# Optimization experiments

Hardware: AMD Instinct MI355X
Metric: run time of the kernel (lower is better)

## Reference

```python
"""One inference step (DEPTH layers) of a hybrid decoder with parallel gated token mixers.

Per layer (sandwich RMSNorm around every sub-layer, Conformer-style macaron FFNs):
  x = x + 0.5 * RMSNorm_post(SwiGLU_1(RMSNorm_pre(x)))
  h = RMSNorm(x); u = h @ W_in  (single combined projection, columns partitioned as
      [A_b | A_c | A_x | B_x | B_gate | gate_A | gate_B])
      branch A (short gated conv): yA = W_outA( A_b * dwconv3( A_c * A_x ) )
      branch B (Griffin recurrent block): yB = W_outB( gelu(B_gate) * RG-LRU( dwconv4(B_x) ) )
      m = (sigmoid(gate_A) * yA + sigmoid(gate_B) * yB) @ W_o
  x = x + RMSNorm_post(m)
  x = x + 0.5 * RMSNorm_post(SwiGLU_2(RMSNorm_pre(x)))
16 learned meta tokens are prepended to every prompt sequence and dropped from y_prompt.

Inputs:
  x_prompt      (BATCH, SEQ, D_MODEL)
  x_sample      (DEC_BATCH, DEC_SEQ, D_MODEL)
  state_conv_a  (DEPTH, DEC_BATCH, CONV_A_W-1, D_CONV)  last rows of A_c*A_x (conv-A input)
  state_conv_b  (DEPTH, DEC_BATCH, CONV_B_W-1, D_RNN)   last rows of B_x (conv-B input)
  state_rglru   (DEPTH, DEC_BATCH, D_RNN)               RG-LRU hidden state
  meta_tokens   (N_META, D_MODEL), then per-layer weights with leading DEPTH axis.
Output tuple:
  (y_prompt (BATCH, SEQ, D_MODEL),
   y_sample (DEC_BATCH, DEC_SEQ, D_MODEL),
   new_conv_a_prompt (DEPTH, BATCH, CONV_A_W-1, D_CONV),
   new_conv_b_prompt (DEPTH, BATCH, CONV_B_W-1, D_RNN),
   new_rglru_prompt  (DEPTH, BATCH, D_RNN),
   new_conv_a_sample (DEPTH, DEC_BATCH, CONV_A_W-1, D_CONV),
   new_conv_b_sample (DEPTH, DEC_BATCH, CONV_B_W-1, D_RNN),
   new_rglru_sample  (DEPTH, DEC_BATCH, D_RNN))
"""
import jax, jax.numpy as jnp
from jax import lax

D_MODEL = 1024
BATCH = 8
SEQ = 2048
DEPTH = 1
DEC_BATCH = 128
DEC_SEQ = 1

N_META = 16
D_CONV = D_MODEL
CONV_A_W = 3
D_RNN = D_MODEL
N_RNN_HEADS = 16
RNN_HEAD_DIM = D_RNN // N_RNN_HEADS
CONV_B_W = 4
RG_C = 8.0
D_FF = 2816
D_IN = 3 * D_CONV + 2 * D_RNN + 2 * D_MODEL
EPS = 1e-6


def _rmsnorm(x, g):
    xf = x.astype(jnp.float32)
    y = xf * lax.rsqrt(jnp.mean(xf * xf, axis=-1, keepdims=True) + EPS) * g.astype(jnp.float32)
    return y.astype(x.dtype)


def _swiglu(x, w_gate, w_up, w_down):
    return (jax.nn.silu(x @ w_gate) * (x @ w_up)) @ w_down


def _causal_dwconv(x, buf, w):
    T = x.shape[1]
    K = w.shape[0]
    xp = jnp.concatenate([buf.astype(x.dtype), x], axis=1)
    y = xp[:, 0:T] * w[0]
    for k in range(1, K):
        y = y + xp[:, k:k + T] * w[k]
    return y, xp[:, xp.shape[1] - (K - 1):]


def _rglru(x, h0, w_r, b_r, w_i, b_i, lam):
    Bsz, T, _ = x.shape
    xh = x.reshape(Bsz, T, N_RNN_HEADS, RNN_HEAD_DIM)
    r = jax.nn.sigmoid((jnp.einsum('bthi,hij->bthj', xh, w_r).reshape(Bsz, T, D_RNN) + b_r).astype(jnp.float32))
    i = jax.nn.sigmoid((jnp.einsum('bthi,hij->bthj', xh, w_i).reshape(Bsz, T, D_RNN) + b_i).astype(jnp.float32))
    log_a = -RG_C * r * jax.nn.softplus(-lam.astype(jnp.float32))
    a = jnp.exp(log_a)
    u = jnp.sqrt(-jnp.expm1(2.0 * log_a)) * (i * x.astype(jnp.float32))

    def step(h, au):
        a_t, u_t = au
        h = a_t * h + u_t
        return h, h

    h_last, hs = lax.scan(step, h0, (jnp.swapaxes(a, 0, 1), jnp.swapaxes(u, 0, 1)))
    return jnp.swapaxes(hs, 0, 1).astype(x.dtype), h_last


def _mixer(h, buf_a, buf_b, h0, p):
    u = h @ p['w_in']
    idx = [D_CONV, 2 * D_CONV, 3 * D_CONV, 3 * D_CONV + D_RNN,
           3 * D_CONV + 2 * D_RNN, 3 * D_CONV + 2 * D_RNN + D_MODEL]
    a_b, a_c, a_x, b_x, b_gate, g_a, g_b = jnp.split(u, idx, axis=-1)
    conv_a, new_buf_a = _causal_dwconv(a_c * a_x, buf_a, p['conv_a_w'])
    y_a = (a_b * conv_a) @ p['w_out_a']
    conv_b, new_buf_b = _causal_dwconv(b_x, buf_b, p['conv_b_w'])
    conv_b = conv_b + p['conv_b_b']
    rg, h_last = _rglru(conv_b, h0, p['w_rg_r'], p['b_rg_r'], p['w_rg_i'], p['b_rg_i'], p['rg_lambda'])
    y_b = (jax.nn.gelu(b_gate, approximate=True) * rg) @ p['w_out_b']
    merged = jax.nn.sigmoid(g_a) * y_a + jax.nn.sigmoid(g_b) * y_b
    return merged @ p['w_o'], new_buf_a, new_buf_b, h_last


def _layer(x, buf_a, buf_b, h0, p):
    x = x + 0.5 * _rmsnorm(_swiglu(_rmsnorm(x, p['g_ffn1_pre']), p['w_ffn1_gate'], p['w_ffn1_up'], p['w_ffn1_down']), p['g_ffn1_post'])
    m, nba, nbb, hl = _mixer(_rmsnorm(x, p['g_mix_pre']), buf_a, buf_b, h0, p)
    x = x + _rmsnorm(m, p['g_mix_post'])
    x = x + 0.5 * _rmsnorm(_swiglu(_rmsnorm(x, p['g_ffn2_pre']), p['w_ffn2_gate'], p['w_ffn2_up'], p['w_ffn2_down']), p['g_ffn2_post'])
    return x, nba, nbb, hl


def setup_inputs(seed: int = 0) -> dict:
    key = jax.random.key(seed)
    ks = iter(jax.random.split(key, 40))
    f32 = jnp.float32

    def nrm(shape, scale):
        return jax.random.normal(next(ks), shape, f32) * scale

    def gain(shape):
        return 1.0 + 0.05 * jax.random.normal(next(ks), shape, f32)

    L = DEPTH
    ac = jax.random.uniform(next(ks), (L, D_RNN), f32, 0.9, 0.999)
    a0 = ac ** (1.0 / RG_C)
    lam = jnp.log(a0) - jnp.log1p(-a0)
    return {
        'x_prompt': nrm((BATCH, SEQ, D_MODEL), 1.0),
        'x_sample': nrm((DEC_BATCH, DEC_SEQ, D_MODEL), 1.0),
        'state_conv_a': nrm((L, DEC_BATCH, CONV_A_W - 1, D_CONV), 1.0),
        'state_conv_b': nrm((L, DEC_BATCH, CONV_B_W - 1, D_RNN), 1.0),
        'state_rglru': nrm((L, DEC_BATCH, D_RNN), 0.5),
        'meta_tokens': nrm((N_META, D_MODEL), 1.0),
        'g_ffn1_pre': gain((L, D_MODEL)),
        'g_ffn1_post': gain((L, D_MODEL)),
        'w_ffn1_gate': nrm((L, D_MODEL, D_FF), D_MODEL ** -0.5),
        'w_ffn1_up': nrm((L, D_MODEL, D_FF), D_MODEL ** -0.5),
        'w_ffn1_down': nrm((L, D_FF, D_MODEL), D_FF ** -0.5),
        'g_mix_pre': gain((L, D_MODEL)),
        'g_mix_post': gain((L, D_MODEL)),
        'w_in': nrm((L, D_MODEL, D_IN), D_MODEL ** -0.5),
        'conv_a_w': nrm((L, CONV_A_W, D_CONV), CONV_A_W ** -0.5),
        'w_out_a': nrm((L, D_CONV, D_MODEL), D_CONV ** -0.5),
        'conv_b_w': nrm((L, CONV_B_W, D_RNN), CONV_B_W ** -0.5),
        'conv_b_b': nrm((L, D_RNN), 0.02),
        'w_rg_r': nrm((L, N_RNN_HEADS, RNN_HEAD_DIM, RNN_HEAD_DIM), RNN_HEAD_DIM ** -0.5),
        'b_rg_r': nrm((L, D_RNN), 0.02),
        'w_rg_i': nrm((L, N_RNN_HEADS, RNN_HEAD_DIM, RNN_HEAD_DIM), RNN_HEAD_DIM ** -0.5),
        'b_rg_i': nrm((L, D_RNN), 0.02),
        'rg_lambda': lam,
        'w_out_b': nrm((L, D_RNN, D_MODEL), D_RNN ** -0.5),
        'w_o': nrm((L, D_MODEL, D_MODEL), D_MODEL ** -0.5),
        'g_ffn2_pre': gain((L, D_MODEL)),
        'g_ffn2_post': gain((L, D_MODEL)),
        'w_ffn2_gate': nrm((L, D_MODEL, D_FF), D_MODEL ** -0.5),
        'w_ffn2_up': nrm((L, D_MODEL, D_FF), D_MODEL ** -0.5),
        'w_ffn2_down': nrm((L, D_FF, D_MODEL), D_FF ** -0.5),
    }


def reference(x_prompt, x_sample, state_conv_a, state_conv_b, state_rglru, meta_tokens,
              g_ffn1_pre, g_ffn1_post, w_ffn1_gate, w_ffn1_up, w_ffn1_down,
              g_mix_pre, g_mix_post, w_in, conv_a_w, w_out_a, conv_b_w, conv_b_b,
              w_rg_r, b_rg_r, w_rg_i, b_rg_i, rg_lambda, w_out_b, w_o,
              g_ffn2_pre, g_ffn2_post, w_ffn2_gate, w_ffn2_up, w_ffn2_down):
    Bp = x_prompt.shape[0]
    meta = jnp.broadcast_to(meta_tokens.astype(x_prompt.dtype)[None], (Bp, N_META, D_MODEL))
    xp = jnp.concatenate([meta, x_prompt], axis=1)
    xs = x_sample
    pa, pb, ph, sa, sb, sh = [], [], [], [], [], []
    for l in range(DEPTH):
        p = {
            'g_ffn1_pre': g_ffn1_pre[l], 'g_ffn1_post': g_ffn1_post[l],
            'w_ffn1_gate': w_ffn1_gate[l], 'w_ffn1_up': w_ffn1_up[l], 'w_ffn1_down': w_ffn1_down[l],
            'g_mix_pre': g_mix_pre[l], 'g_mix_post': g_mix_post[l], 'w_in': w_in[l],
            'conv_a_w': conv_a_w[l], 'w_out_a': w_out_a[l], 'conv_b_w': conv_b_w[l], 'conv_b_b': conv_b_b[l],
            'w_rg_r': w_rg_r[l], 'b_rg_r': b_rg_r[l], 'w_rg_i': w_rg_i[l], 'b_rg_i': b_rg_i[l],
            'rg_lambda': rg_lambda[l], 'w_out_b': w_out_b[l], 'w_o': w_o[l],
            'g_ffn2_pre': g_ffn2_pre[l], 'g_ffn2_post': g_ffn2_post[l],
            'w_ffn2_gate': w_ffn2_gate[l], 'w_ffn2_up': w_ffn2_up[l], 'w_ffn2_down': w_ffn2_down[l],
        }
        za = jnp.zeros((Bp, CONV_A_W - 1, D_CONV), xp.dtype)
        zb = jnp.zeros((Bp, CONV_B_W - 1, D_RNN), xp.dtype)
        zh = jnp.zeros((Bp, D_RNN), jnp.float32)
        xp, nba, nbb, nh = _layer(xp, za, zb, zh, p)
        pa.append(nba.astype(state_conv_a.dtype))
        pb.append(nbb.astype(state_conv_b.dtype))
        ph.append(nh.astype(state_rglru.dtype))
        xs, nba, nbb, nh = _layer(xs, state_conv_a[l], state_conv_b[l], state_rglru[l].astype(jnp.float32), p)
        sa.append(nba.astype(state_conv_a.dtype))
        sb.append(nbb.astype(state_conv_b.dtype))
        sh.append(nh.astype(state_rglru.dtype))
    y_prompt = xp[:, N_META:]
    y_sample = xs
    return (y_prompt, y_sample, jnp.stack(pa), jnp.stack(pb), jnp.stack(ph), jnp.stack(sa), jnp.stack(sb), jnp.stack(sh))
```

## Files before the change

kernel.hip:

```cpp
#include <hip/hip_runtime.h>
#include <hip/hip_cooperative_groups.h>
#include <cstdio>
namespace cg = cooperative_groups;

#ifndef REP_MASK
#define REP_MASK 0
#endif
#ifndef SINGLE_LAUNCH
#define SINGLE_LAUNCH 1
#endif

#define LAS __attribute__((address_space(3)))
typedef unsigned short bf16_t;
typedef short bf16x8 __attribute__((ext_vector_type(8)));
typedef float f32x4 __attribute__((ext_vector_type(4)));
typedef unsigned u32x4 __attribute__((ext_vector_type(4)));
typedef unsigned u32x2 __attribute__((ext_vector_type(2)));

constexpr int D = 1024, DFF = 2816, DIN = 7168;
constexpr int NB = 8, SEQ = 2048, NMETA = 16, TP = SEQ + NMETA;
constexpr int MP = NB * TP;
constexpr int NS = 128;
constexpr int M = MP + NS;
constexpr int CHUNK = 48, NCH = TP / CHUNK;
constexpr float EPS = 1e-6f;

constexpr size_t O_YP = 0, O_YS = 16777216, O_CAP = O_YS + 131072, O_CBP = O_CAP + 16384, O_RGP = O_CBP + 24576,
                 O_CAS = O_RGP + 8192, O_CBS = O_CAS + 262144, O_RGS = O_CBS + 393216;

constexpr size_t SLOT = (size_t)M * D;
constexpr size_t SB = SLOT * 2;
constexpr size_t WS_U = 0;
constexpr size_t WS_ACT = 0;
constexpr size_t WS_Y = 3 * SB;
constexpr size_t WS_PY = 4 * SB;
constexpr int MAINR = 64 * 256;
constexpr size_t WS_WGU = 5 * SB;
constexpr size_t WS_WD = WS_WGU + (size_t)5632 * 1024 * 2;
constexpr size_t WS_H = 6 * SB;
constexpr size_t WS_WIN = 7 * SB;
constexpr size_t WS_POAB = WS_WIN;
constexpr size_t WS_WOAB = WS_WIN + (size_t)7168 * 1024 * 2;
constexpr size_t WS_WO = WS_WOAB + (size_t)2 * 1024 * 1024 * 2;
constexpr size_t WS_WRG = WS_WO + (size_t)1024 * 1024 * 2;
constexpr size_t WS_SUMM = WS_WRG + (size_t)2 * 16 * 64 * 64 * 2;
constexpr size_t WS_SC = WS_SUMM + (size_t)NB * NCH * D * 2 * 4;
constexpr size_t WS_LC = WS_SC + 98304;
constexpr size_t WS_BAR = WS_SC + 131072;
constexpr size_t WS_END = WS_BAR + 16384;
static_assert(WS_END <= (size_t)256 * 1024 * 1024, "workspace");

struct Params { const float* in[30]; float* out; unsigned char* ws; };

__device__ __forceinline__ unsigned cvt_pk_bf16(float lo, float hi) { unsigned r; asm volatile("v_cvt_pk_bf16_f32 %0, %1, %2" : "=v"(r) : "v"(lo), "v"(hi)); return r; }
__device__ __forceinline__ bf16_t f2bf(float f) { return (bf16_t)(cvt_pk_bf16(f, 0.f) & 0xffffu); }
__device__ __forceinline__ float bf2f(bf16_t b) { return __uint_as_float(((unsigned)b) << 16); }
__device__ __forceinline__ float bflo(unsigned w) { return __uint_as_float(w << 16); }
__device__ __forceinline__ float bfhi(unsigned w) { return __uint_as_float(w & 0xffff0000u); }
__device__ __forceinline__ float sigm(float x) { return __builtin_amdgcn_rcpf(1.0f + __expf(-x)); }
__device__ __forceinline__ float gelu_tanh(float x) { const float t = 1.5957691216057308f * (x + 0.044715f * x * x * x); return x * sigm(t); }
__device__ __forceinline__ float wave_sum(float v, int lane) {
#pragma unroll
    for (int o = 32; o >= 1; o >>= 1) v += __int_as_float(__builtin_amdgcn_ds_bpermute((lane ^ o) << 2, __float_as_int(v)));
    return v;
}
__device__ __forceinline__ const float* x0row(const Params& p, int r) {
    if (r >= MP) return p.in[1] + (size_t)(r - MP) * D;
    const int b = r / TP, t = r - b * TP;
    if (t < NMETA) return p.in[5] + (size_t)t * D;
    return p.in[0] + ((size_t)b * SEQ + (t - NMETA)) * D;
}

namespace pg8 {
constexpr int BM = 256, BK = 64, HALF = 128, HTB = HALF * BK * 2, STAGE_BYTES = 8 * HTB, NXCD = 8, WGM = 8;
__host__ __device__ __forceinline__ int lds_byte(int r, int c) { const int st = (r >> 4) * 2 + (c >> 5), rr = r & 15, cc = c & 31, ob = rr * 64 + cc * 2; return st * 1024 + (ob ^ (((ob >> 9) & 1) << 5)); }
__host__ __device__ __forceinline__ void stage_rc(int b, int& R, int& C) { const int st = b / 1024, sb = b % 1024, swz = sb ^ (((sb >> 9) & 1) << 5); R = (st >> 1) * 16 + swz / 64; C = (st & 1) * 32 + (swz % 64) / 2; }
__host__ __device__ __forceinline__ int perm32(int rho) { const int n = rho >> 4, i = rho & 15; return 8 * (i >> 2) + 4 * n + (i & 3); }

struct Unit { int pm, pn, z, k0, nk, part; };
struct Gemm { const bf16_t* A; const bf16_t* Bt; int M, N, K; size_t zA, zB; };

struct StaticOrder {
    int nM, nN, nwg, G, c, ntf;
    __device__ void init(int M_, int N_, int K_, int G_, int c_) { nM = M_ / BM; nN = N_ / BM; nwg = nM * nN; G = G_; c = c_; ntf = K_ / BK; }
    __device__ bool map(long L, Unit& u) const {
        if (L >= nwg) return false;
        int wgid = (int)L; { const int q = nwg / NXCD, r = nwg % NXCD, xcd = wgid % NXCD, off = wgid / NXCD; wgid = (xcd < r ? xcd * (q + 1) : r * (q + 1) + (xcd - r) * q) + off; }
        const int nig = WGM * nN, gid = wgid / nig, fm = gid * WGM, gsz = (nM - fm) < WGM ? (nM - fm) : WGM;
        u.pm = fm + ((wgid % nig) % gsz); u.pn = (wgid % nig) / gsz; u.z = 0; u.k0 = 0; u.nk = ntf; u.part = -1; return true;
    }
    __device__ bool next(int i, Unit& u) const { return map((long)i * G + c, u); }
};
struct SplitOrder : StaticOrder {
    int nsplit, nkm;
    __device__ void init(int N_, int K_, int G_, int c_, int nsplit_, int nkm_) { StaticOrder::init(64 * BM, N_, K_, G_, c_); nsplit = nsplit_; nkm = nkm_; }
    __device__ bool next(int i, Unit& u) const {
        const long L = (long)i * G + c; bool ok;
        if (L < nwg) ok = map(L, u);
        else { const int L2 = (int)(L - nwg); ok = L2 < nN * nsplit; const int ks = L2 / nN; u.pm = 64; u.pn = L2 - ks * nN; u.k0 = ks * nkm; u.nk = nkm; u.part = ks; }
        u.z = u.pn >> 2; u.pn &= 3; return ok;
    }
};
// ... 319 lines not shown
        if (g < 2) {
#pragma unroll
            for (int tt = 0; tt < 16; ++tt) xn[tt] = bx0[(r0 + 16 + tt) * D + c];
        }
#pragma unroll
        for (int tt = 0; tt < 16; ++tt) { const float x = bf2f(xr[tt]); const float cb = w0 * xm3 + w1 * xm2 + w2 * xm1 + w3 * x + cbias; xm3 = xm2; xm2 = xm1; xm1 = x;
            cbT[tt * 72 + lane] = f2bf(cb); xu[tt * 68 + lane] = cb; }
        __builtin_amdgcn_wave_barrier();
        const bf16x8 a0 = *(const LAS bf16x8*)(cbT + fr * 72 + fq * 8), a1 = *(const LAS bf16x8*)(cbT + fr * 72 + 32 + fq * 8);
        f32x4 accR[4], accI[4];
#pragma unroll
        for (int nt = 0; nt < 4; ++nt) {
            const bf16x8 r0w = *(const LAS bf16x8*)(wq + nt * 2304), r1w = *(const LAS bf16x8*)(wq + nt * 2304 + 64);
            const bf16x8 i0w = *(const LAS bf16x8*)(wq + 9216 + nt * 2304), i1w = *(const LAS bf16x8*)(wq + 9216 + nt * 2304 + 64);
            accR[nt] = __builtin_amdgcn_mfma_f32_16x16x32_bf16(a0, r0w, (f32x4){0.f, 0.f, 0.f, 0.f}, 0, 0, 0);
            accR[nt] = __builtin_amdgcn_mfma_f32_16x16x32_bf16(a1, r1w, accR[nt], 0, 0, 0);
            accI[nt] = __builtin_amdgcn_mfma_f32_16x16x32_bf16(a0, i0w, (f32x4){0.f, 0.f, 0.f, 0.f}, 0, 0, 0);
            accI[nt] = __builtin_amdgcn_mfma_f32_16x16x32_bf16(a1, i1w, accI[nt], 0, 0, 0);
        }
#pragma unroll
        for (int nt = 0; nt < 4; ++nt)
#pragma unroll
            for (int i = 0; i < 4; ++i) { const int idx = (fq * 4 + i) * 68 + nt * 16 + fr; const float x = xu[idx];
                const float r = sigm(accR[nt][i] + brv[nt]), ig = sigm(accI[nt][i] + biv[nt]);
                const float la = lcv[nt] * r; const float a = __expf(la);
                const float z2 = 2.0f * la;
                const float m2s = -z2 * (1.0f + z2 * (0.5f + z2 * (0.16666667f + z2 * (0.041666668f + z2 * (0.0083333338f + z2 * 0.0013888889f)))));
                const float m2 = z2 > -0.25f ? m2s : 1.0f - a * a;
                xu[idx] = __builtin_amdgcn_sqrtf(m2) * ig * x; aS[idx] = a; }
        __builtin_amdgcn_wave_barrier();
#pragma unroll
        for (int tt = 0; tt < 16; ++tt) { const float a = aS[tt * 68 + lane], uu = xu[tt * 68 + lane]; hh = a * hh + uu; ap *= a;
            const float gl = gelu_tanh(bf2f(gr[tt]));
            if (!dry) bg0[(r0 + tt) * D + c] = f2bf(gl * hh);
            pp0[(r0 + tt) * D + c] = f2bf(gl * ap); }
        __builtin_amdgcn_wave_barrier();
        if (g < 2) {
#pragma unroll
            for (int tt = 0; tt < 16; ++tt) xr[tt] = xn[tt];
        }
    }
    *(float2*)(summ + (((size_t)b * NCH + j) * D + c) * 2) = make_float2(ap, hh);
    if (j == NCH - 1) { p.out[O_CBP + ((size_t)b * 3 + 0) * D + c] = xm3; p.out[O_CBP + ((size_t)b * 3 + 1) * D + c] = xm2; p.out[O_CBP + ((size_t)b * 3 + 2) * D + c] = xm1; }
}
__device__ __forceinline__ void sample_item(const Params& p, int k, int h, LAS unsigned char* wl, const LAS unsigned char* wlds, int lane) {
    bf16_t* U = (bf16_t*)(p.ws + WS_U);
    const int c = h * 64 + lane, fr = lane & 15, fq = lane >> 4;
    const size_t row0 = (size_t)MP + (size_t)k * 16; const int s0 = k * 16;
    const bf16_t* bx0 = U + 3 * SLOT + row0 * D; bf16_t* bg0 = U + 1 * SLOT + row0 * D;
    const LAS unsigned char* wq = wlds + fr * 144 + fq * 16;
    float brv[4], biv[4], lcv[4];
#pragma unroll
    for (int nt = 0; nt < 4; ++nt) { const int ch = h * 64 + nt * 16 + fr; brv[nt] = p.in[19][ch]; biv[nt] = p.in[21][ch]; lcv[nt] = ((const float*)(p.ws + WS_LC))[ch]; }
    const float w0 = p.in[16][c], w1 = p.in[16][D + c], w2 = p.in[16][2 * D + c], w3 = p.in[16][3 * D + c], cbias = p.in[17][c];
    LAS unsigned short* cbT = (LAS unsigned short*)wl;
    LAS float* xu = (LAS float*)(wl + 2304);
    LAS float* aS = (LAS float*)(wl + 2304 + 4352);
    const float* sb = p.in[3] + (size_t)s0 * 3 * D + c;
#pragma unroll
    for (int tt = 0; tt < 16; ++tt) {
        const float x = bf2f(bx0[tt * D + c]); const float t0 = sb[(tt * 3 + 0) * D], t1 = sb[(tt * 3 + 1) * D], t2 = sb[(tt * 3 + 2) * D];
        const float cb = w0 * t0 + w1 * t1 + w2 * t2 + w3 * x + cbias;
        float* ob = p.out + O_CBS + ((size_t)(s0 + tt) * 3) * D + c; ob[0] = t1; ob[D] = t2; ob[2 * D] = x;
        cbT[tt * 72 + lane] = f2bf(cb); xu[tt * 68 + lane] = cb;
    }
    __builtin_amdgcn_wave_barrier();
    const bf16x8 a0 = *(const LAS bf16x8*)(cbT + fr * 72 + fq * 8), a1 = *(const LAS bf16x8*)(cbT + fr * 72 + 32 + fq * 8);
    f32x4 accR[4], accI[4];
#pragma unroll
    for (int nt = 0; nt < 4; ++nt) {
        const bf16x8 r0w = *(const LAS bf16x8*)(wq + nt * 2304), r1w = *(const LAS bf16x8*)(wq + nt * 2304 + 64);
        const bf16x8 i0w = *(const LAS bf16x8*)(wq + 9216 + nt * 2304), i1w = *(const LAS bf16x8*)(wq + 9216 + nt * 2304 + 64);
        accR[nt] = __builtin_amdgcn_mfma_f32_16x16x32_bf16(a0, r0w, (f32x4){0.f, 0.f, 0.f, 0.f}, 0, 0, 0);
        accR[nt] = __builtin_amdgcn_mfma_f32_16x16x32_bf16(a1, r1w, accR[nt], 0, 0, 0);
        accI[nt] = __builtin_amdgcn_mfma_f32_16x16x32_bf16(a0, i0w, (f32x4){0.f, 0.f, 0.f, 0.f}, 0, 0, 0);
        accI[nt] = __builtin_amdgcn_mfma_f32_16x16x32_bf16(a1, i1w, accI[nt], 0, 0, 0);
    }
#pragma unroll
    for (int nt = 0; nt < 4; ++nt)
#pragma unroll
        for (int i = 0; i < 4; ++i) { const int idx = (fq * 4 + i) * 68 + nt * 16 + fr; const float x = xu[idx];
            const float r = sigm(accR[nt][i] + brv[nt]), ig = sigm(accI[nt][i] + biv[nt]);
            const float la = lcv[nt] * r; const float a = __expf(la);
            const float z2 = 2.0f * la;
            const float m2s = -z2 * (1.0f + z2 * (0.5f + z2 * (0.16666667f + z2 * (0.041666668f + z2 * (0.0083333338f + z2 * 0.0013888889f)))));
            const float m2 = z2 > -0.25f ? m2s : 1.0f - a * a;
            xu[idx] = __builtin_amdgcn_sqrtf(m2) * ig * x; aS[idx] = a; }
    __builtin_amdgcn_wave_barrier();
#pragma unroll
    for (int tt = 0; tt < 16; ++tt) {
        const float hn = aS[tt * 68 + lane] * p.in[4][(size_t)(s0 + tt) * D + c] + xu[tt * 68 + lane];
        p.out[O_RGS + (size_t)(s0 + tt) * D + c] = hn;
        bg0[tt * D + c] = f2bf(gelu_tanh(bf2f(bg0[tt * D + c])) * hn);
    }
    __builtin_amdgcn_wave_barrier();
}
__device__ __forceinline__ void scan_phase(const Params& p, LAS unsigned char* lds, int tid, bool dry) {
    const int wid = __builtin_amdgcn_readfirstlane(tid >> 6), lane = tid & 63;
    LAS unsigned char* wl = lds + wid * WL_BYTES;
    LAS unsigned char* wlds = lds + 8 * WL_BYTES;
    const int h = blockIdx.x & 15;
    {
        const bf16_t* wt = (const bf16_t*)(p.ws + WS_WRG);
#pragma unroll
        for (int q = 0; q < 2; ++q) { const int e = tid + q * 512, g = e >> 9, jrow = (e >> 3) & 63, pc = e & 7;
            *(LAS u32x4*)(wlds + g * 9216 + jrow * 144 + pc * 16) = *(const u32x4*)(wt + (size_t)g * 65536 + (size_t)(h * 64 + jrow) * 64 + pc * 8); }
    }
    __syncthreads();
    const int nbh = gridDim.x >> 4;
    for (int it = (blockIdx.x >> 4) * 8 + wid; it < NB * NCH; it += nbh * 8) scan_item(p, it / NCH, it % NCH, h, wl, wlds, lane, dry);
    if (!dry && wid < 2 && (int)(blockIdx.x >> 4) >= nbh - 4) {
        const int k = ((int)(blockIdx.x >> 4) - (nbh - 4)) * 2 + wid;
        if (k < NS / 16) sample_item(p, k, h, wl, wlds, lane);
    }
    __syncthreads();
}
__device__ __forceinline__ void fix_phase(const Params& p, LAS unsigned char* lds, int tid, bool dry) {
    bf16_t* zb = (bf16_t*)(p.ws + WS_U) + 1 * SLOT; const bf16_t* pp = (const bf16_t*)p.out;
    const float* summ = (const float*)(p.ws + WS_SUMM);
    LAS float* cs = (LAS float*)lds;
    for (int it = blockIdx.x; it < NB * (NCH - 1); it += gridDim.x) {
        const int b = it / (NCH - 1), j = it % (NCH - 1) + 1;
#pragma unroll
        for (int cq = 0; cq < 2; ++cq) {
            const int c = tid + cq * 512; const float* sp = summ + ((size_t)b * NCH * D + c) * 2; float hh = 0.f;
            for (int i0 = 0; i0 < j; i0 += 16) {
                float va[16], vh[16];
#pragma unroll
                for (int k = 0; k < 16; ++k) { if (i0 + k < j) { const float2 v = *(const float2*)(sp + (size_t)(i0 + k) * D * 2); va[k] = v.x; vh[k] = v.y; } else { va[k] = 1.f; vh[k] = 0.f; } }
#pragma unroll
                for (int k = 0; k < 16; ++k) hh = va[k] * hh + vh[k];
            }
            cs[c] = hh;
            if (j == NCH - 1) { const float2 v = *(const float2*)(sp + (size_t)j * D * 2); p.out[O_RGP + (size_t)b * D + c] = v.x * hh + v.y; }
        }
        __syncthreads();
        const size_t row0 = (size_t)b * TP + (size_t)j * CHUNK;
#pragma unroll 4
        for (int q = 0; q < CHUNK * 128 / 512; ++q) {
            const int e = tid + q * 512, tt = e >> 7, vc = e & 127; const size_t o = (row0 + tt) * D + vc * 8;
            const u32x4 zq = *(const u32x4*)(zb + o), pq = *(const u32x4*)(pp + o);
            const f32x4 c0 = *(const LAS f32x4*)(cs + vc * 8), c1 = *(const LAS f32x4*)(cs + vc * 8 + 4);
            u32x4 w;
            w.x = cvt_pk_bf16(bflo(zq.x) + bflo(pq.x) * c0[0], bfhi(zq.x) + bfhi(pq.x) * c0[1]); w.y = cvt_pk_bf16(bflo(zq.y) + bflo(pq.y) * c0[2], bfhi(zq.y) + bfhi(pq.y) * c0[3]);
            w.z = cvt_pk_bf16(bflo(zq.z) + bflo(pq.z) * c1[0], bfhi(zq.z) + bfhi(pq.z) * c1[1]); w.w = cvt_pk_bf16(bflo(zq.w) + bflo(pq.w) * c1[2], bfhi(zq.w) + bfhi(pq.w) * c1[3]);
            if (!dry) *(u32x4*)(zb + o) = w;
        }
        __syncthreads();
    }
}
__device__ __forceinline__ void za_phase(const Params& p, int tid, bool dry) {
    bf16_t* U = (bf16_t*)(p.ws + WS_U); bf16_t* ab = U; const bf16_t* ca = U + 2 * SLOT;
    const float* cw = p.in[14];
    for (int idx = blockIdx.x * 512 + tid; idx < NB * 129 * 128; idx += gridDim.x * 512) {
        const int vc = idx & 127, tb = (idx >> 7) % 129, b = idx / (128 * 129); const int c0 = vc * 8;
        float w[3][8];
#pragma unroll
        for (int k = 0; k < 3; ++k) { const f32x4 a = *(const f32x4*)(cw + k * D + c0), bq = *(const f32x4*)(cw + k * D + c0 + 4);
#pragma unroll
            for (int e = 0; e < 4; ++e) { w[k][e] = a[e]; w[k][4 + e] = bq[e]; } }
        const size_t r0 = (size_t)b * TP + (size_t)tb * 16;
        float p2[8], p1[8];
        if (tb > 0) { const u32x4 q2 = *(const u32x4*)(ca + (r0 - 2) * D + c0), q1 = *(const u32x4*)(ca + (r0 - 1) * D + c0);
#pragma unroll
            for (int e = 0; e < 4; ++e) { p2[2 * e] = bflo(q2[e]); p2[2 * e + 1] = bfhi(q2[e]); p1[2 * e] = bflo(q1[e]); p1[2 * e + 1] = bfhi(q1[e]); } }
        else {
#pragma unroll
            for (int e = 0; e < 8; ++e) { p2[e] = 0.f; p1[e] = 0.f; } }
#pragma unroll 4
        for (int tt = 0; tt < 16; ++tt) {
            const u32x4 qc = *(const u32x4*)(ca + (r0 + tt) * D + c0), qa = *(const u32x4*)(ab + (r0 + tt) * D + c0);
            float cv[8], av[8], zv[8];
#pragma unroll
            for (int e = 0; e < 4; ++e) { cv[2 * e] = bflo(qc[e]); cv[2 * e + 1] = bfhi(qc[e]); av[2 * e] = bflo(qa[e]); av[2 * e + 1] = bfhi(qa[e]); }
#pragma unroll
            for (int e = 0; e < 8; ++e) { zv[e] = av[e] * (w[0][e] * p2[e] + w[1][e] * p1[e] + w[2][e] * cv[e]); p2[e] = p1[e]; p1[e] = cv[e]; }
            u32x4 o; o.x = cvt_pk_bf16(zv[0], zv[1]); o.y = cvt_pk_bf16(zv[2], zv[3]); o.z = cvt_pk_bf16(zv[4], zv[5]); o.w = cvt_pk_bf16(zv[6], zv[7]);
            if (!dry) *(u32x4*)(ab + (r0 + tt) * D + c0) = o;
        }
        if (tb == 128) {
            float* o2 = p.out + O_CAP + ((size_t)b * 2 + 0) * D + c0; float* o1 = p.out + O_CAP + ((size_t)b * 2 + 1) * D + c0;
            *(f32x4*)o2 = (f32x4){p2[0], p2[1], p2[2], p2[3]}; *(f32x4*)(o2 + 4) = (f32x4){p2[4], p2[5], p2[6], p2[7]};
            *(f32x4*)o1 = (f32x4){p1[0], p1[1], p1[2], p1[3]}; *(f32x4*)(o1 + 4) = (f32x4){p1[4], p1[5], p1[6], p1[7]};
        }
    }
    if (!dry) {
        for (int idx = blockIdx.x * 512 + tid; idx < NS * 128; idx += gridDim.x * 512) {
            const int vc = idx & 127, sm = idx >> 7, c0 = vc * 8; const size_t ro = (size_t)(MP + sm) * D + c0;
            const u32x4 qc = *(const u32x4*)(ca + ro), qa = *(const u32x4*)(ab + ro);
            const float* sa = p.in[2] + (size_t)sm * 2 * D + c0;
            float h0[8], h1[8], cv[8], zv[8];
            { const f32x4 a0 = *(const f32x4*)sa, a1 = *(const f32x4*)(sa + 4), b0 = *(const f32x4*)(sa + D), b1 = *(const f32x4*)(sa + D + 4);
#pragma unroll
              for (int e = 0; e < 4; ++e) { h0[e] = a0[e]; h0[4 + e] = a1[e]; h1[e] = b0[e]; h1[4 + e] = b1[e]; } }
#pragma unroll
            for (int e = 0; e < 4; ++e) { cv[2 * e] = bflo(qc[e]); cv[2 * e + 1] = bfhi(qc[e]); }
#pragma unroll
            for (int e = 0; e < 8; ++e) { const float wa0 = cw[c0 + e], wa1 = cw[D + c0 + e], wa2 = cw[2 * D + c0 + e];
                const float av = (e & 1) ? bfhi(qa[e >> 1]) : bflo(qa[e >> 1]); zv[e] = av * (wa0 * h0[e] + wa1 * h1[e] + wa2 * cv[e]); }
            u32x4 o; o.x = cvt_pk_bf16(zv[0], zv[1]); o.y = cvt_pk_bf16(zv[2], zv[3]); o.z = cvt_pk_bf16(zv[4], zv[5]); o.w = cvt_pk_bf16(zv[6], zv[7]);
            *(u32x4*)(ab + ro) = o;
            float* o0 = p.out + O_CAS + ((size_t)sm * 2 + 0) * D + c0; float* o1 = o0 + D;
            *(f32x4*)o0 = (f32x4){h1[0], h1[1], h1[2], h1[3]}; *(f32x4*)(o0 + 4) = (f32x4){h1[4], h1[5], h1[6], h1[7]};
            *(f32x4*)o1 = (f32x4){cv[0], cv[1], cv[2], cv[3]}; *(f32x4*)(o1 + 4) = (f32x4){cv[4], cv[5], cv[6], cv[7]};
        }
    }
}

__device__ __forceinline__ void merge_phase(const Params& p, int tid) {
    const bf16_t* U = (const bf16_t*)(p.ws + WS_U); bf16_t* H = (bf16_t*)p.out; const float* PO = (const float*)(p.ws + WS_POAB);
    for (size_t i = (size_t)blockIdx.x * 512 + tid; i < SLOT / 8; i += (size_t)gridDim.x * 512) {
        const u32x4 ga = *(const u32x4*)(U + 4 * SLOT + i * 8), gb = *(const u32x4*)(U + 5 * SLOT + i * 8);
        float ya[8], yb[8];
        const int row = (int)(i >> 7);
        if (row < MAINR) {
            const u32x4 a = *(const u32x4*)(U + 2 * SLOT + i * 8), b = *(const u32x4*)(U + 3 * SLOT + i * 8);
#pragma unroll
            for (int e = 0; e < 4; ++e) { ya[2 * e] = bflo(a[e]); ya[2 * e + 1] = bfhi(a[e]); yb[2 * e] = bflo(b[e]); yb[2 * e + 1] = bfhi(b[e]); }
        } else {
            const size_t o = (size_t)(row - MAINR) * D + (size_t)(i & 127) * 8;
#pragma unroll
            for (int e = 0; e < 8; ++e) { ya[e] = 0.f; yb[e] = 0.f; }
#pragma unroll
            for (int ks = 0; ks < 4; ++ks) {
                const f32x4 a0 = *(const f32x4*)(PO + (size_t)(ks * 2 + 0) * (256 * D) + o), a1 = *(const f32x4*)(PO + (size_t)(ks * 2 + 0) * (256 * D) + o + 4);
                const f32x4 b0 = *(const f32x4*)(PO + (size_t)(ks * 2 + 1) * (256 * D) + o), b1 = *(const f32x4*)(PO + (size_t)(ks * 2 + 1) * (256 * D) + o + 4);
#pragma unroll
                for (int e = 0; e < 4; ++e) { ya[e] += a0[e]; ya[4 + e] += a1[e]; yb[e] += b0[e]; yb[4 + e] += b1[e]; }
            }
        }
        u32x4 o4;
#pragma unroll
        for (int e = 0; e < 4; ++e) { const float lo = sigm(bflo(ga[e])) * ya[2 * e] + sigm(bflo(gb[e])) * yb[2 * e], hi = sigm(bfhi(ga[e])) * ya[2 * e + 1] + sigm(bfhi(gb[e])) * yb[2 * e + 1]; o4[e] = cvt_pk_bf16(lo, hi); }
        *(u32x4*)(H + i * 8) = o4;
    }
}

#define XB_TMO      128
#define XB_XCNT(j)  (256  + 64 * (j))
#define XB_XSUB(j)  (1280 + 64 * (j))
#define XB_XGEN(j)  (2304 + 64 * (j))
#define XB_TOP      3328
#define XB_TOPGEN   3392
#define XCD_BAR_WORDS 3456
#define XB_SPIN_CAP (1u << 18)
__device__ __forceinline__ unsigned xb_ld(unsigned* p)              { return __hip_atomic_load(p, __ATOMIC_RELAXED, __HIP_MEMORY_SCOPE_AGENT); }
__device__ __forceinline__ unsigned xb_add(unsigned* p, unsigned v) { return __hip_atomic_fetch_add(p, v, __ATOMIC_RELAXED, __HIP_MEMORY_SCOPE_AGENT); }
__device__ __forceinline__ unsigned xb_xcc_id() { return (unsigned)__builtin_amdgcn_s_getreg((3 << 11) | 20) & 0xFu; }
#define XB_SPIN(cond, bar) do { unsigned _sp = 0; while (cond) { __builtin_amdgcn_s_sleep(1); \
    if ((++_sp & 255u) == 0u) { if (xb_ld(&(bar)[XB_TMO])) break; if (_sp > XB_SPIN_CAP) { atomicAdd(&(bar)[XB_TMO], 1u); break; } } } } while (0)
struct XcdBarrier { unsigned* bar; unsigned x; volatile LAS unsigned* st; };
__device__ __forceinline__ XcdBarrier xcd_barrier_post(unsigned* bar, volatile LAS unsigned* st) {
    XcdBarrier b; b.bar = bar; b.x = xb_xcc_id(); b.st = st;
    if (threadIdx.x == 0) (void)xb_add(&bar[XB_XCNT(b.x)], 1u);
    return b;
}
__device__ __forceinline__ void xcd_barrier_complete(unsigned* bar, unsigned x, unsigned& nloc, unsigned& nx) {
    const unsigned G = gridDim.x * gridDim.y * gridDim.z;
    unsigned sum, cnt, mine, sp = 0u;
    for (;;) {
        sum = 0u; cnt = 0u; mine = 0u;
#pragma unroll
        for (unsigned j = 0; j < 16; ++j) { const unsigned c = xb_ld(&bar[XB_XCNT(j)]); sum += c; cnt += (c > 0u) ? 1u : 0u; mine = (j == x) ? c : mine; }
        if (sum == G) break;
        __builtin_amdgcn_s_sleep(1);
        if ((++sp & 255u) == 0u) { if (xb_ld(&bar[XB_TMO])) break; if (sp > XB_SPIN_CAP) { atomicAdd(&bar[XB_TMO], 1u); break; } }
    }
    nloc = mine > 0u ? mine : 1u; nx = cnt > 0u ? cnt : 1u;
}
__device__ __forceinline__ void xcd_barrier(const XcdBarrier& b) {
    asm volatile("s_waitcnt vmcnt(0)" ::: "memory");
    __syncthreads();
    if (threadIdx.x == 0) {
        unsigned* bar = b.bar;
        __builtin_amdgcn_s_waitcnt(0);
        unsigned nloc = b.st[0], nx = b.st[1];
        if (nloc == 0u) { xcd_barrier_complete(bar, b.x, nloc, nx); b.st[0] = nloc; b.st[1] = nx; }
        const unsigned old = xb_add(&bar[XB_XSUB(b.x)], 1u);
        const unsigned gen = old / nloc;
        if (old + 1u == (gen + 1u) * nloc) {
            __builtin_amdgcn_fence(__ATOMIC_RELEASE, "agent");
            asm volatile("s_waitcnt vmcnt(0)" ::: "memory");
            const unsigned og = xb_add(&bar[XB_TOP], 1u);
            const unsigned tg = og / nx;
            if (og + 1u == (tg + 1u) * nx) xb_add(&bar[XB_TOPGEN], 1u);
            else XB_SPIN(xb_ld(&bar[XB_TOPGEN]) == tg, bar);
            __builtin_amdgcn_fence(__ATOMIC_ACQUIRE, "agent");
            xb_add(&bar[XB_XGEN(b.x)], 1u);
            asm volatile("s_waitcnt vmcnt(0)" ::: "memory");
        } else {
            XB_SPIN(xb_ld(&bar[XB_XGEN(b.x)]) == gen, bar);
            __builtin_amdgcn_fence(__ATOMIC_ACQUIRE, "agent");
            asm volatile("s_waitcnt vmcnt(0)" ::: "memory");
        }
    }
    __syncthreads();
}

constexpr int NPHASE = 14;
constexpr int LDS_BYTES = 131072 + 16;
__global__ void __launch_bounds__(512, 2) mk_fwd(Params p, int ph_lo, int ph_hi) {
    extern __shared__ __attribute__((aligned(16))) unsigned char shm[];
    LAS unsigned char* lds = (LAS unsigned char*)shm;
    cg::grid_group grid = cg::this_grid();
    if (threadIdx.x == 0) { *(LAS u32x4*)(lds + 131072) = (u32x4){0u, 0u, 0u, 0u}; }
    __syncthreads();
    const XcdBarrier xb = xcd_barrier_post((unsigned*)(p.ws + WS_BAR), (volatile LAS unsigned*)(lds + 131072));
    for (int ph2 = ph_lo * 2; ph2 < ph_hi * 2; ++ph2) {
        const int ph = ph2 >> 1; const bool dry = !(ph2 & 1);
        if (dry && !((REP_MASK >> ph) & 1)) continue;
        int tid = threadIdx.x; asm volatile("" : "+v"(tid));
        if (ph == 0) {
            convert_set(p, 0, lds, tid);
            bf16_t* wt = (bf16_t*)(p.ws + WS_WRG);
            for (int o = blockIdx.x * 512 + tid; o < 2 * 65536; o += gridDim.x * 512) { const int g = o >> 16, h = (o >> 12) & 15, j = (o >> 6) & 63, i = o & 63;
                wt[o] = f2bf((g ? p.in[20] : p.in[18])[(size_t)(h * 64 + i) * 64 + j]); }
            if (blockIdx.x * 512 + tid < D) { const int ch = blockIdx.x * 512 + tid; ((float*)(p.ws + WS_LC))[ch] = -8.0f * log1pf(expf(-p.in[22][ch])); }
            norm_phase(p, 0, tid, dry, 0);
        } else if (ph == 1 || ph == 11) {
            pg8::Gemm g{(const bf16_t*)(p.ws + WS_H), (const bf16_t*)(p.ws + WS_WGU), M, 2 * DFF, D, 0, 0};
            pg8::StaticOrder S; S.init(M, 2 * DFF, D, gridDim.x, blockIdx.x);
            pg8::EpiGU E{(bf16_t*)(p.ws + WS_ACT), dry};
            pg8::gemm_phase(lds, g, S, E);
        } else if (ph == 2 || ph == 12 || ph == 9 || ph == 7) {
            const bool dn = (ph == 2 || ph == 12), oab = (ph == 7);
            pg8::Gemm g{dn ? (const bf16_t*)(p.ws + WS_ACT) : (oab ? (const bf16_t*)(p.ws + WS_U) : (const bf16_t*)p.out), (const bf16_t*)(p.ws + (dn ? WS_WD : (oab ? WS_WOAB : WS_WO))), M, D, dn ? DFF : D, SB, (size_t)1024 * 1024 * 2};
            pg8::SplitOrder S; S.init(oab ? 2 * D : D, dn ? DFF : D, gridDim.x, blockIdx.x, dn ? 11 : 4, 4);
            pg8::EpiBF E{(bf16_t*)(p.ws + (oab ? WS_U + 2 * SB : WS_Y)), SLOT, (float*)(p.ws + (oab ? WS_POAB : WS_PY)), oab ? 2 : 1};
            pg8::gemm_phase(lds, g, S, E);
            if (!dry && ph == 2) convert_set(p, 2, lds, tid);
            if (!dry && ph == 9) convert_set(p, 1, lds, tid);
        } else if (ph == 3) {
            norm_phase(p, 1, tid, dry, 11);
        } else if (ph == 4) {
            pg8::Gemm g{(const bf16_t*)(p.ws + WS_H), (const bf16_t*)(p.ws + WS_WIN), M, DIN, D, 0, 0};
            pg8::StaticOrder S; S.init(M, DIN, D, gridDim.x, blockIdx.x);
            pg8::EpiIN E{(bf16_t*)(p.ws + WS_U)};
            pg8::gemm_phase(lds, g, S, E);
        } else if (ph == 5) {
            scan_phase(p, lds, tid, dry);
        } else if (ph == 6) {
            fix_phase(p, lds, tid, dry);
            za_phase(p, tid, dry);
        } else if (ph == 8) {
            merge_phase(p, tid);
        } else if (ph == 10) {
            norm_phase(p, 2, tid, dry, 4);
        } else if (ph == 13) {
            norm_phase(p, 3, tid, dry, 11);
        }
        if (ph2 + 1 < ph_hi * 2) { if (ph_hi > NPHASE) grid.sync(); else xcd_barrier(xb); }
    }
}

extern "C" void kernel_launch(void* const* d_in, const int* in_sizes, int n_in, void* d_out, int out_size, void* d_ws, size_t ws_size, hipStream_t stream) {
    if (n_in != 30 || ws_size < WS_END) { fprintf(stderr, "kernel_launch: unexpected n_in %d / ws_size %zu (need %zu)\n", n_in, ws_size, (size_t)WS_END); return; }
    Params p{};
    for (int i = 0; i < 30; ++i) p.in[i] = (const float*)d_in[i];
    p.out = (float*)d_out; p.ws = (unsigned char*)d_ws;
    (void)hipFuncSetAttribute((const void*)mk_fwd, hipFuncAttributeMaxDynamicSharedMemorySize, LDS_BYTES);
    static int grid_blocks = 0;
    if (!grid_blocks) {
        int dev = 0, cus = 0, per_cu = 0;
        (void)hipGetDevice(&dev);
        (void)hipDeviceGetAttribute(&cus, hipDeviceAttributeMultiprocessorCount, dev);
        (void)hipOccupancyMaxActiveBlocksPerMultiprocessor(&per_cu, (const void*)mk_fwd, 512, LDS_BYTES);
        if (per_cu < 1) { fprintf(stderr, "kernel_launch: occupancy query says %d blocks/CU\n", per_cu); per_cu = 1; }
        grid_blocks = cus;
    }
    (void)hipMemsetAsync((unsigned char*)d_ws + WS_BAR, 0, 16384, stream);
// ... 10 lines not shown
```

Before: 1.261 ms.

## Precompute sample conv partial sums early and batch loads ahead of use

Partial sums of the depthwise conv-A and conv-B over the cached state rows are now computed in phase 0 into new workspace buffers, and the shifted state outputs are written there too. This takes that work and its state reads off the later sample and conv phases. Several streaming loops (chunk-carry fixup, conv-A, merge, and sample h0/gate loads) are restructured to issue four loads before computing, to raise memory-level parallelism. The cost is extra register pressure and more work in phase 0.

```diff
diff --git a/kernel.hip b/kernel.hip
--- a/kernel.hip
+++ b/kernel.hip
@@ -47,7 +47,9 @@
 constexpr size_t WS_SC = WS_SUMM + (size_t)NB * NCH * D * 2 * 4;
 constexpr size_t WS_LC = WS_SC + 98304;
 constexpr size_t WS_BAR = WS_SC + 131072;
-constexpr size_t WS_END = WS_BAR + 16384;
+constexpr size_t WS_PCB = WS_BAR + 16384;
+constexpr size_t WS_PCA = WS_PCB + (size_t)NS * D * 4;
+constexpr size_t WS_END = WS_PCA + (size_t)NS * D * 4;
 static_assert(WS_END <= (size_t)256 * 1024 * 1024, "workspace");
 
 struct Params { const float* in[30]; float* out; unsigned char* ws; };
@@ -473,17 +475,19 @@
     float brv[4], biv[4], lcv[4];
 #pragma unroll
     for (int nt = 0; nt < 4; ++nt) { const int ch = h * 64 + nt * 16 + fr; brv[nt] = p.in[19][ch]; biv[nt] = p.in[21][ch]; lcv[nt] = ((const float*)(p.ws + WS_LC))[ch]; }
-    const float w0 = p.in[16][c], w1 = p.in[16][D + c], w2 = p.in[16][2 * D + c], w3 = p.in[16][3 * D + c], cbias = p.in[17][c];
+    const float w3 = p.in[16][3 * D + c];
     LAS unsigned short* cbT = (LAS unsigned short*)wl;
     LAS float* xu = (LAS float*)(wl + 2304);
     LAS float* aS = (LAS float*)(wl + 2304 + 4352);
-    const float* sb = p.in[3] + (size_t)s0 * 3 * D + c;
-#pragma unroll
-    for (int tt = 0; tt < 16; ++tt) {
-        const float x = bf2f(bx0[tt * D + c]); const float t0 = sb[(tt * 3 + 0) * D], t1 = sb[(tt * 3 + 1) * D], t2 = sb[(tt * 3 + 2) * D];
-        const float cb = w0 * t0 + w1 * t1 + w2 * t2 + w3 * x + cbias;
-        float* ob = p.out + O_CBS + ((size_t)(s0 + tt) * 3) * D + c; ob[0] = t1; ob[D] = t2; ob[2 * D] = x;
-        cbT[tt * 72 + lane] = f2bf(cb); xu[tt * 68 + lane] = cb;
+    const float* pcb = (const float*)(p.ws + WS_PCB) + (size_t)s0 * D + c;
+    {
+        bf16_t xr[16]; float pc[16];
+#pragma unroll
+        for (int tt = 0; tt < 16; ++tt) { xr[tt] = bx0[tt * D + c]; pc[tt] = pcb[tt * D]; }
+#pragma unroll
+        for (int tt = 0; tt < 16; ++tt) { const float x = bf2f(xr[tt]); const float cb = pc[tt] + w3 * x;
+            p.out[O_CBS + ((size_t)(s0 + tt) * 3 + 2) * D + c] = x;
+            cbT[tt * 72 + lane] = f2bf(cb); xu[tt * 68 + lane] = cb; }
     }
     __builtin_amdgcn_wave_barrier();
     const bf16x8 a0 = *(const LAS bf16x8*)(cbT + fr * 72 + fq * 8), a1 = *(const LAS bf16x8*)(cbT + fr * 72 + 32 + fq * 8);
@@ -508,11 +512,16 @@
             const float m2 = z2 > -0.25f ? m2s : 1.0f - a * a;
             xu[idx] = __builtin_amdgcn_sqrtf(m2) * ig * x; aS[idx] = a; }
     __builtin_amdgcn_wave_barrier();
-#pragma unroll
-    for (int tt = 0; tt < 16; ++tt) {
-        const float hn = aS[tt * 68 + lane] * p.in[4][(size_t)(s0 + tt) * D + c] + xu[tt * 68 + lane];
-        p.out[O_RGS + (size_t)(s0 + tt) * D + c] = hn;
-        bg0[tt * D + c] = f2bf(gelu_tanh(bf2f(bg0[tt * D + c])) * hn);
+    {
+        float h0[16]; bf16_t gq[16];
+#pragma unroll
+        for (int tt = 0; tt < 16; ++tt) { h0[tt] = p.in[4][(size_t)(s0 + tt) * D + c]; gq[tt] = bg0[tt * D + c]; }
+#pragma unroll
+        for (int tt = 0; tt < 16; ++tt) {
+            const float hn = aS[tt * 68 + lane] * h0[tt] + xu[tt * 68 + lane];
+            p.out[O_RGS + (size_t)(s0 + tt) * D + c] = hn;
+            bg0[tt * D + c] = f2bf(gelu_tanh(bf2f(gq[tt])) * hn);
+        }
     }
     __builtin_amdgcn_wave_barrier();
 }
@@ -557,15 +566,17 @@
         }
         __syncthreads();
         const size_t row0 = (size_t)b * TP + (size_t)j * CHUNK;
-#pragma unroll 4
-        for (int q = 0; q < CHUNK * 128 / 512; ++q) {
-            const int e = tid + q * 512, tt = e >> 7, vc = e & 127; const size_t o = (row0 + tt) * D + vc * 8;
-            const u32x4 zq = *(const u32x4*)(zb + o), pq = *(const u32x4*)(pp + o);
-            const f32x4 c0 = *(const LAS f32x4*)(cs + vc * 8), c1 = *(const LAS f32x4*)(cs + vc * 8 + 4);
-            u32x4 w;
-            w.x = cvt_pk_bf16(bflo(zq.x) + bflo(pq.x) * c0[0], bfhi(zq.x) + bfhi(pq.x) * c0[1]); w.y = cvt_pk_bf16(bflo(zq.y) + bflo(pq.y) * c0[2], bfhi(zq.y) + bfhi(pq.y) * c0[3]);
-            w.z = cvt_pk_bf16(bflo(zq.z) + bflo(pq.z) * c1[0], bfhi(zq.z) + bfhi(pq.z) * c1[1]); w.w = cvt_pk_bf16(bflo(zq.w) + bflo(pq.w) * c1[2], bfhi(zq.w) + bfhi(pq.w) * c1[3]);
-            if (!dry) *(u32x4*)(zb + o) = w;
+        for (int q0 = 0; q0 < CHUNK * 128 / 512; q0 += 4) {
+            u32x4 zq[4], pq[4];
+#pragma unroll
+            for (int k = 0; k < 4; ++k) { const int e = tid + (q0 + k) * 512, tt = e >> 7, vc = e & 127; const size_t o = (row0 + tt) * D + vc * 8; zq[k] = *(const u32x4*)(zb + o); pq[k] = *(const u32x4*)(pp + o); }
+#pragma unroll
+            for (int k = 0; k < 4; ++k) { const int e = tid + (q0 + k) * 512, tt = e >> 7, vc = e & 127; const size_t o = (row0 + tt) * D + vc * 8;
+                const f32x4 c0 = *(const LAS f32x4*)(cs + vc * 8), c1 = *(const LAS f32x4*)(cs + vc * 8 + 4);
+                u32x4 w;
+                w.x = cvt_pk_bf16(bflo(zq[k].x) + bflo(pq[k].x) * c0[0], bfhi(zq[k].x) + bfhi(pq[k].x) * c0[1]); w.y = cvt_pk_bf16(bflo(zq[k].y) + bflo(pq[k].y) * c0[2], bfhi(zq[k].y) + bfhi(pq[k].y) * c0[3]);
+                w.z = cvt_pk_bf16(bflo(zq[k].z) + bflo(pq[k].z) * c1[0], bfhi(zq[k].z) + bfhi(pq[k].z) * c1[1]); w.w = cvt_pk_bf16(bflo(zq[k].w) + bflo(pq[k].w) * c1[2], bfhi(zq[k].w) + bfhi(pq[k].w) * c1[3]);
+                if (!dry) *(u32x4*)(zb + o) = w; }
         }
         __syncthreads();
     }
@@ -588,16 +599,21 @@
         else {
 #pragma unroll
             for (int e = 0; e < 8; ++e) { p2[e] = 0.f; p1[e] = 0.f; } }
-#pragma unroll 4
-        for (int tt = 0; tt < 16; ++tt) {
-            const u32x4 qc = *(const u32x4*)(ca + (r0 + tt) * D + c0), qa = *(const u32x4*)(ab + (r0 + tt) * D + c0);
-            float cv[8], av[8], zv[8];
-#pragma unroll
-            for (int e = 0; e < 4; ++e) { cv[2 * e] = bflo(qc[e]); cv[2 * e + 1] = bfhi(qc[e]); av[2 * e] = bflo(qa[e]); av[2 * e + 1] = bfhi(qa[e]); }
-#pragma unroll
-            for (int e = 0; e < 8; ++e) { zv[e] = av[e] * (w[0][e] * p2[e] + w[1][e] * p1[e] + w[2][e] * cv[e]); p2[e] = p1[e]; p1[e] = cv[e]; }
-            u32x4 o; o.x = cvt_pk_bf16(zv[0], zv[1]); o.y = cvt_pk_bf16(zv[2], zv[3]); o.z = cvt_pk_bf16(zv[4], zv[5]); o.w = cvt_pk_bf16(zv[6], zv[7]);
-            if (!dry) *(u32x4*)(ab + (r0 + tt) * D + c0) = o;
+        for (int t4 = 0; t4 < 16; t4 += 4) {
+            u32x4 qcs[4], qas[4];
+#pragma unroll
+            for (int k = 0; k < 4; ++k) { qcs[k] = *(const u32x4*)(ca + (r0 + t4 + k) * D + c0); qas[k] = *(const u32x4*)(ab + (r0 + t4 + k) * D + c0); }
+#pragma unroll
+            for (int k = 0; k < 4; ++k) {
+                const u32x4 qc = qcs[k], qa = qas[k];
+                float cv[8], av[8], zv[8];
+#pragma unroll
+                for (int e = 0; e < 4; ++e) { cv[2 * e] = bflo(qc[e]); cv[2 * e + 1] = bfhi(qc[e]); av[2 * e] = bflo(qa[e]); av[2 * e + 1] = bfhi(qa[e]); }
+#pragma unroll
+                for (int e = 0; e < 8; ++e) { zv[e] = av[e] * (w[0][e] * p2[e] + w[1][e] * p1[e] + w[2][e] * cv[e]); p2[e] = p1[e]; p1[e] = cv[e]; }
+                u32x4 o; o.x = cvt_pk_bf16(zv[0], zv[1]); o.y = cvt_pk_bf16(zv[2], zv[3]); o.z = cvt_pk_bf16(zv[4], zv[5]); o.w = cvt_pk_bf16(zv[6], zv[7]);
+                if (!dry) *(u32x4*)(ab + (r0 + t4 + k) * D + c0) = o;
+            }
         }
         if (tb == 128) {
             float* o2 = p.out + O_CAP + ((size_t)b * 2 + 0) * D + c0; float* o1 = p.out + O_CAP + ((size_t)b * 2 + 1) * D + c0;
@@ -609,51 +625,58 @@
         for (int idx = blockIdx.x * 512 + tid; idx < NS * 128; idx += gridDim.x * 512) {
             const int vc = idx & 127, sm = idx >> 7, c0 = vc * 8; const size_t ro = (size_t)(MP + sm) * D + c0;
             const u32x4 qc = *(const u32x4*)(ca + ro), qa = *(const u32x4*)(ab + ro);
-            const float* sa = p.in[2] + (size_t)sm * 2 * D + c0;
-            float h0[8], h1[8], cv[8], zv[8];
-            { const f32x4 a0 = *(const f32x4*)sa, a1 = *(const f32x4*)(sa + 4), b0 = *(const f32x4*)(sa + D), b1 = *(const f32x4*)(sa + D + 4);
-#pragma unroll
-              for (int e = 0; e < 4; ++e) { h0[e] = a0[e]; h0[4 + e] = a1[e]; h1[e] = b0[e]; h1[4 + e] = b1[e]; } }
+            const float* pca = (const float*)(p.ws + WS_PCA) + (size_t)sm * D + c0;
+            float hp[8], cv[8], zv[8];
+            { const f32x4 a0 = *(const f32x4*)pca, a1 = *(const f32x4*)(pca + 4);
+#pragma unroll
+              for (int e = 0; e < 4; ++e) { hp[e] = a0[e]; hp[4 + e] = a1[e]; } }
 #pragma unroll
             for (int e = 0; e < 4; ++e) { cv[2 * e] = bflo(qc[e]); cv[2 * e + 1] = bfhi(qc[e]); }
 #pragma unroll
-            for (int e = 0; e < 8; ++e) { const float wa0 = cw[c0 + e], wa1 = cw[D + c0 + e], wa2 = cw[2 * D + c0 + e];
-                const float av = (e & 1) ? bfhi(qa[e >> 1]) : bflo(qa[e >> 1]); zv[e] = av * (wa0 * h0[e] + wa1 * h1[e] + wa2 * cv[e]); }
+            for (int e = 0; e < 8; ++e) { const float av = (e & 1) ? bfhi(qa[e >> 1]) : bflo(qa[e >> 1]); zv[e] = av * (hp[e] + cw[2 * D + c0 + e] * cv[e]); }
             u32x4 o; o.x = cvt_pk_bf16(zv[0], zv[1]); o.y = cvt_pk_bf16(zv[2], zv[3]); o.z = cvt_pk_bf16(zv[4], zv[5]); o.w = cvt_pk_bf16(zv[6], zv[7]);
             *(u32x4*)(ab + ro) = o;
-            float* o0 = p.out + O_CAS + ((size_t)sm * 2 + 0) * D + c0; float* o1 = o0 + D;
-            *(f32x4*)o0 = (f32x4){h1[0], h1[1], h1[2], h1[3]}; *(f32x4*)(o0 + 4) = (f32x4){h1[4], h1[5], h1[6], h1[7]};
+            float* o1 = p.out + O_CAS + ((size_t)sm * 2 + 1) * D + c0;
             *(f32x4*)o1 = (f32x4){cv[0], cv[1], cv[2], cv[3]}; *(f32x4*)(o1 + 4) = (f32x4){cv[4], cv[5], cv[6], cv[7]};
         }
     }
 }
 
+__device__ __forceinline__ u32x4 merge_math(const u32x4& ga, const u32x4& gb, const float (&ya)[8], const float (&yb)[8]) {
+    u32x4 o4;
+#pragma unroll
+    for (int e = 0; e < 4; ++e) { const float lo = sigm(bflo(ga[e])) * ya[2 * e] + sigm(bflo(gb[e])) * yb[2 * e], hi = sigm(bfhi(ga[e])) * ya[2 * e + 1] + sigm(bfhi(gb[e])) * yb[2 * e + 1]; o4[e] = cvt_pk_bf16(lo, hi); }
+    return o4;
+}
 __device__ __forceinline__ void merge_phase(const Params& p, int tid) {
     const bf16_t* U = (const bf16_t*)(p.ws + WS_U); bf16_t* H = (bf16_t*)p.out; const float* PO = (const float*)(p.ws + WS_POAB);
-    for (size_t i = (size_t)blockIdx.x * 512 + tid; i < SLOT / 8; i += (size_t)gridDim.x * 512) {
+    const size_t G = (size_t)gridDim.x * 512, NMAIN = (size_t)MAINR * 128;
+    for (size_t i0 = (size_t)blockIdx.x * 512 + tid; i0 < NMAIN; i0 += 4 * G) {
+        u32x4 ga[4], gb[4], a[4], b[4];
+#pragma unroll
+        for (int k = 0; k < 4; ++k) { const size_t i = i0 + k * G; if (i < NMAIN) { ga[k] = *(const u32x4*)(U + 4 * SLOT + i * 8); gb[k] = *(const u32x4*)(U + 5 * SLOT + i * 8); a[k] = *(const u32x4*)(U + 2 * SLOT + i * 8); b[k] = *(const u32x4*)(U + 3 * SLOT + i * 8); } }
+#pragma unroll
+        for (int k = 0; k < 4; ++k) { const size_t i = i0 + k * G; if (i < NMAIN) {
+            float ya[8], yb[8];
+#pragma unroll
+            for (int e = 0; e < 4; ++e) { ya[2 * e] = bflo(a[k][e]); ya[2 * e + 1] = bfhi(a[k][e]); yb[2 * e] = bflo(b[k][e]); yb[2 * e + 1] = bfhi(b[k][e]); }
+            *(u32x4*)(H + i * 8) = merge_math(ga[k], gb[k], ya, yb); } }
+    }
+    for (size_t i = NMAIN + (size_t)blockIdx.x * 512 + tid; i < SLOT / 8; i += G) {
         const u32x4 ga = *(const u32x4*)(U + 4 * SLOT + i * 8), gb = *(const u32x4*)(U + 5 * SLOT + i * 8);
         float ya[8], yb[8];
         const int row = (int)(i >> 7);
-        if (row < MAINR) {
-            const u32x4 a = *(const u32x4*)(U + 2 * SLOT + i * 8), b = *(const u32x4*)(U + 3 * SLOT + i * 8);
-#pragma unroll
-            for (int e = 0; e < 4; ++e) { ya[2 * e] = bflo(a[e]); ya[2 * e + 1] = bfhi(a[e]); yb[2 * e] = bflo(b[e]); yb[2 * e + 1] = bfhi(b[e]); }
-        } else {
-            const size_t o = (size_t)(row - MAINR) * D + (size_t)(i & 127) * 8;
-#pragma unroll
-            for (int e = 0; e < 8; ++e) { ya[e] = 0.f; yb[e] = 0.f; }
-#pragma unroll
-            for (int ks = 0; ks < 4; ++ks) {
-                const f32x4 a0 = *(const f32x4*)(PO + (size_t)(ks * 2 + 0) * (256 * D) + o), a1 = *(const f32x4*)(PO + (size_t)(ks * 2 + 0) * (256 * D) + o + 4);
-                const f32x4 b0 = *(const f32x4*)(PO + (size_t)(ks * 2 + 1) * (256 * D) + o), b1 = *(const f32x4*)(PO + (size_t)(ks * 2 + 1) * (256 * D) + o + 4);
-#pragma unroll
-                for (int e = 0; e < 4; ++e) { ya[e] += a0[e]; ya[4 + e] += a1[e]; yb[e] += b0[e]; yb[4 + e] += b1[e]; }
-            }
-        }
-        u32x4 o4;
-#pragma unroll
-        for (int e = 0; e < 4; ++e) { const float lo = sigm(bflo(ga[e])) * ya[2 * e] + sigm(bflo(gb[e])) * yb[2 * e], hi = sigm(bfhi(ga[e])) * ya[2 * e + 1] + sigm(bfhi(gb[e])) * yb[2 * e + 1]; o4[e] = cvt_pk_bf16(lo, hi); }
-        *(u32x4*)(H + i * 8) = o4;
+        const size_t o = (size_t)(row - MAINR) * D + (size_t)(i & 127) * 8;
+#pragma unroll
+        for (int e = 0; e < 8; ++e) { ya[e] = 0.f; yb[e] = 0.f; }
+#pragma unroll
+        for (int ks = 0; ks < 4; ++ks) {
+            const f32x4 a0 = *(const f32x4*)(PO + (size_t)(ks * 2 + 0) * (256 * D) + o), a1 = *(const f32x4*)(PO + (size_t)(ks * 2 + 0) * (256 * D) + o + 4);
+            const f32x4 b0 = *(const f32x4*)(PO + (size_t)(ks * 2 + 1) * (256 * D) + o), b1 = *(const f32x4*)(PO + (size_t)(ks * 2 + 1) * (256 * D) + o + 4);
+#pragma unroll
+            for (int e = 0; e < 4; ++e) { ya[e] += a0[e]; ya[4 + e] += a1[e]; yb[e] += b0[e]; yb[4 + e] += b1[e]; }
+        }
+        *(u32x4*)(H + i * 8) = merge_math(ga, gb, ya, yb);
     }
 }
 
@@ -737,6 +760,15 @@
             for (int o = blockIdx.x * 512 + tid; o < 2 * 65536; o += gridDim.x * 512) { const int g = o >> 16, h = (o >> 12) & 15, j = (o >> 6) & 63, i = o & 63;
                 wt[o] = f2bf((g ? p.in[20] : p.in[18])[(size_t)(h * 64 + i) * 64 + j]); }
             if (blockIdx.x * 512 + tid < D) { const int ch = blockIdx.x * 512 + tid; ((float*)(p.ws + WS_LC))[ch] = -8.0f * log1pf(expf(-p.in[22][ch])); }
+            for (int e = blockIdx.x * 512 + tid; e < NS * D; e += gridDim.x * 512) {
+                const int sm = e >> 10, c = e & 1023;
+                const float t0 = p.in[3][((size_t)sm * 3 + 0) * D + c], t1 = p.in[3][((size_t)sm * 3 + 1) * D + c], t2 = p.in[3][((size_t)sm * 3 + 2) * D + c];
+                const float a0 = p.in[2][((size_t)sm * 2 + 0) * D + c], a1 = p.in[2][((size_t)sm * 2 + 1) * D + c];
+                ((float*)(p.ws + WS_PCB))[e] = p.in[16][c] * t0 + p.in[16][D + c] * t1 + p.in[16][2 * D + c] * t2 + p.in[17][c];
+                ((float*)(p.ws + WS_PCA))[e] = p.in[14][c] * a0 + p.in[14][D + c] * a1;
+                p.out[O_CBS + ((size_t)sm * 3 + 0) * D + c] = t1; p.out[O_CBS + ((size_t)sm * 3 + 1) * D + c] = t2;
+                p.out[O_CAS + ((size_t)sm * 2 + 0) * D + c] = a1;
+            }
             norm_phase(p, 0, tid, dry, 0);
         } else if (ph == 1 || ph == 11) {
             pg8::Gemm g{(const bf16_t*)(p.ws + WS_H), (const bf16_t*)(p.ws + WS_WGU), M, 2 * DFF, D, 0, 0};
```

New measurement: 1.257 ms. Within noise of the previous version (-0.4%).
